# Performance work log

Hardware: AMD Instinct MI355X
Metric: run time of the kernel (lower is better)

## Reference

```python
import math
import jax, jax.numpy as jnp
from jax import lax

D_MODEL = 1024
BATCH = 16
SEQ = 2048
DEPTH = 2

GRID_W = 64
CTX_LEN = 256
ROPE_THETA = 10000.0
NORM_EPS = 1e-6
SUBLN_EPS = 1e-5
LN_EPS = 1e-5
Q_BLOCK = 128

A_GROUPS = 8
A_WIDTH = D_MODEL // 2
A_GROUP_DIM = A_WIDTH // A_GROUPS
A_CHUNK = 128

B_HEADS = 4
B_HEAD_DIM = 64
B_V_DIM = 2 * B_HEAD_DIM
B_WIDTH = B_HEADS * B_V_DIM
B_QK = B_HEADS * 2 * B_HEAD_DIM

EVEN_IN = 3 * A_WIDTH + 2 * B_QK + 2 * B_WIDTH
EVEN_MIX = A_WIDTH + B_WIDTH
EVEN_SPLITS = (A_WIDTH, 2 * A_WIDTH, 3 * A_WIDTH, 3 * A_WIDTH + B_QK,
               3 * A_WIDTH + 2 * B_QK, 3 * A_WIDTH + 2 * B_QK + B_WIDTH)

C_HEADS = 8
C_NOPE = 128
C_ROPE = 64
C_V = 128
C_Q_RANK = 256
C_KV_RANK = 128
C_WIDTH = C_HEADS * C_V
ODD_IN = C_Q_RANK + C_KV_RANK + C_ROPE + C_WIDTH
ODD_SPLITS = (C_Q_RANK, C_Q_RANK + C_KV_RANK, C_Q_RANK + C_KV_RANK + C_ROPE)

N_EVEN = (DEPTH + 1) // 2
N_ODD = DEPTH // 2


F32 = jnp.float32


def rms_norm(x, w, eps=NORM_EPS):
    xf = x.astype(F32)
    y = xf * lax.rsqrt(jnp.mean(xf * xf, axis=-1, keepdims=True) + eps)
    return (y * w.astype(F32)).astype(x.dtype)


def layer_norm(x, w, b, eps=LN_EPS):
    xf = x.astype(F32)
    mu = jnp.mean(xf, axis=-1, keepdims=True)
    xc = xf - mu
    y = xc * lax.rsqrt(jnp.mean(xc * xc, axis=-1, keepdims=True) + eps)
    return (y * w.astype(F32) + b.astype(F32)).astype(x.dtype)


def adaln_terms(cond, w_ada, b_ada):
    m = jax.nn.silu(cond) @ w_ada + b_ada
    return jnp.split(m, 3, axis=-1)


def axial_rope_tables(seq, dim):
    rows = seq // GRID_W
    row = jnp.repeat(jnp.arange(rows), GRID_W).astype(F32)
    col = jnp.tile(jnp.arange(GRID_W), rows).astype(F32)
    half = dim // 2
    inv = ROPE_THETA ** (-jnp.arange(0, half, 2, dtype=F32) / half)
    ang_r = row[:, None] * inv[None, :]
    ang_c = col[:, None] * inv[None, :]
    ang = jnp.concatenate([ang_r, ang_r, ang_c, ang_c], axis=-1)
    return jnp.cos(ang), jnp.sin(ang)


def apply_rope(x, cos, sin):
    extra = x.ndim - 3
    shp = (1, cos.shape[0]) + (1,) * extra + (cos.shape[1],)
    c = cos.reshape(shp)
    s = sin.reshape(shp)
    seg = x.reshape(x.shape[:-1] + (2, 2, x.shape[-1] // 4))
    rot = jnp.concatenate([-seg[..., 1:, :], seg[..., :1, :]], axis=-2).reshape(x.shape)
    return (x.astype(F32) * c + rot.astype(F32) * s).astype(x.dtype)


def sweep_query_blocks(fn, q):
    b, s = q.shape[0], q.shape[1]
    nb = s // Q_BLOCK
    qb = jnp.moveaxis(q.reshape((b, nb, Q_BLOCK) + q.shape[2:]), 1, 0)
    ob = lax.map(fn, qb)
    return jnp.moveaxis(ob, 0, 1).reshape((b, s) + ob.shape[3:])


def spatial_gating(u, v, w_s, b_s, ln_w, ln_b):
    bsz, length, _ = v.shape
    vn = layer_norm(v, ln_w, ln_b)
    vc = vn.reshape(bsz, length // A_CHUNK, A_CHUNK, A_GROUPS, A_GROUP_DIM)
    mixed = jnp.einsum('gpq,bnqgd->bnpgd', w_s, vc) + b_s.T[None, None, :, :, None]
    return u * mixed.reshape(bsz, length, A_WIDTH)


def diff_attn_core(q, k, v, lam):
    s = jnp.einsum('bqhmd,bkhmd->bhmqk', q, k).astype(F32) * (B_HEAD_DIM ** -0.5)
    p = jax.nn.softmax(s, axis=-1)
    a = p[:, :, 0] - lam * p[:, :, 1]
    return jnp.einsum('bhqk,bkhd->bqhd', a.astype(v.dtype), v)


def mla_core(q, k, v):
    s = jnp.einsum('bqhd,bkhd->bhqk', q, k).astype(F32) * ((C_NOPE + C_ROPE) ** -0.5)
    p = jax.nn.softmax(s, axis=-1)
    return jnp.einsum('bhqk,bkhd->bqhd', p.astype(v.dtype), v)


def even_mixer(xl, xc, need_ctx, li, w_in, w_s, b_s, ln_w, ln_b, lq1, lk1, lq2, lk2, subln_w, w_out):
    bsz, seq, _ = xl.shape
    clen = xc.shape[1]
    cos, sin = axial_rope_tables(seq, B_HEAD_DIM)
    lam_init = 0.8 - 0.6 * math.exp(-0.3 * li)
    lam = (jnp.exp(jnp.sum(lq1.astype(F32) * lk1.astype(F32)))
           - jnp.exp(jnp.sum(lq2.astype(F32) * lk2.astype(F32))) + lam_init)

    au_l, av_l, az_l, bq_l, bk_l, bv_l, bz_l = jnp.split(xl @ w_in, EVEN_SPLITS, axis=-1)
    au_c, av_c, az_c, bq_c, bk_c, bv_c, bz_c = jnp.split(xc @ w_in, EVEN_SPLITS, axis=-1)

    def a_branch(u, v, z):
        return spatial_gating(jax.nn.gelu(u, approximate=False), jax.nn.gelu(v, approximate=False),
                              w_s, b_s, ln_w, ln_b) * jax.nn.silu(z)

    def b_post(o, z, length):
        o = rms_norm(o, subln_w, SUBLN_EPS) * (1.0 - lam_init)
        return o.reshape(bsz, length, B_WIDTH) * jax.nn.silu(z)

    qk_shape_l = (bsz, seq, B_HEADS, 2, B_HEAD_DIM)
    qk_shape_c = (bsz, clen, B_HEADS, 2, B_HEAD_DIM)
    q_l = apply_rope(bq_l.reshape(qk_shape_l), cos, sin)
    k_l = apply_rope(bk_l.reshape(qk_shape_l), cos, sin)
    v_l = bv_l.reshape(bsz, seq, B_HEADS, B_V_DIM)
    k_c = bk_c.reshape(qk_shape_c)
    v_c = bv_c.reshape(bsz, clen, B_HEADS, B_V_DIM)
    k_all = jnp.concatenate([k_c, k_l], axis=1)
    v_all = jnp.concatenate([v_c, v_l], axis=1)

    ob_l = sweep_query_blocks(lambda qb: diff_attn_core(qb, k_all, v_all, lam), q_l)
    out_l = jnp.concatenate([a_branch(au_l, av_l, az_l), b_post(ob_l, bz_l, seq)], axis=-1) @ w_out

    out_c = None
    if need_ctx:
        q_c = bq_c.reshape(qk_shape_c)
        ob_c = diff_attn_core(q_c, k_c, v_c, lam)
        out_c = jnp.concatenate([a_branch(au_c, av_c, az_c), b_post(ob_c, bz_c, clen)], axis=-1) @ w_out
    return out_l, out_c


def odd_mixer(xl, xc, need_ctx, w_in, q_norm_w, wq_b, kv_norm_w, wkv_b, w_out):
    bsz, seq, _ = xl.shape
    clen = xc.shape[1]
    cos, sin = axial_rope_tables(seq, C_ROPE)

    cq_l, ckv_l, kr_l, z_l = jnp.split(xl @ w_in, ODD_SPLITS, axis=-1)
    cq_c, ckv_c, kr_c, z_c = jnp.split(xc @ w_in, ODD_SPLITS, axis=-1)

    def queries(cq, length):
        q = (rms_norm(cq, q_norm_w) @ wq_b).reshape(bsz, length, C_HEADS, C_NOPE + C_ROPE)
        return q[..., :C_NOPE], q[..., C_NOPE:]

    def keys_values(ckv, k_rope, length):
        kv = (rms_norm(ckv, kv_norm_w) @ wkv_b).reshape(bsz, length, C_HEADS, C_NOPE + C_V)
        k_rope_h = jnp.broadcast_to(k_rope[:, :, None, :], (bsz, length, C_HEADS, C_ROPE))
        return jnp.concatenate([kv[..., :C_NOPE], k_rope_h], axis=-1), kv[..., C_NOPE:]

    qn_l, qr_l = queries(cq_l, seq)
    q_l = jnp.concatenate([qn_l, apply_rope(qr_l, cos, sin)], axis=-1)
    kr_l_rot = apply_rope(kr_l[:, :, None, :], cos, sin)[:, :, 0, :]
    k_l, v_l = keys_values(ckv_l, kr_l_rot, seq)
    k_c, v_c = keys_values(ckv_c, kr_c, clen)
    k_all = jnp.concatenate([k_c, k_l], axis=1)
    v_all = jnp.concatenate([v_c, v_l], axis=1)

    o_l = sweep_query_blocks(lambda qb: mla_core(qb, k_all, v_all), q_l)
    out_l = (o_l.reshape(bsz, seq, C_WIDTH) * jax.nn.silu(z_l)) @ w_out

    out_c = None
    if need_ctx:
        qn_c, qr_c = queries(cq_c, clen)
        q_c = jnp.concatenate([qn_c, qr_c], axis=-1)
        o_c = mla_core(q_c, k_c, v_c)
        out_c = (o_c.reshape(bsz, clen, C_WIDTH) * jax.nn.silu(z_c)) @ w_out
    return out_l, out_c


def setup_inputs(seed: int = 0) -> dict:
    key = jax.random.key(seed)
    ks = jax.random.split(key, 32)
    nrm = jax.random.normal
    D = D_MODEL
    return {
        'x': nrm(ks[0], (BATCH, SEQ, D), F32),
        'c': nrm(ks[1], (BATCH, D), F32),
        'ctx': nrm(ks[2], (BATCH, CTX_LEN, D), F32),
        'c_ctx': nrm(ks[3], (D,), F32),
        'norm_w': 1.0 + 0.02 * nrm(ks[4], (DEPTH, D), F32),
        'ada_w': 0.5 * D ** -0.5 * nrm(ks[5], (DEPTH, D, 3 * D), F32),
        'ada_b': 0.01 * nrm(ks[6], (DEPTH, 3 * D), F32),
        'even_w_in': D ** -0.5 * nrm(ks[7], (N_EVEN, D, EVEN_IN), F32),
        'a_ws': A_CHUNK ** -0.5 * nrm(ks[8], (N_EVEN, A_GROUPS, A_CHUNK, A_CHUNK), F32),
        'a_bs': 1.0 + 0.02 * nrm(ks[9], (N_EVEN, A_GROUPS, A_CHUNK), F32),
        'a_ln_w': 1.0 + 0.02 * nrm(ks[10], (N_EVEN, A_WIDTH), F32),
        'a_ln_b': 0.01 * nrm(ks[11], (N_EVEN, A_WIDTH), F32),
        'b_lq1': 0.1 * nrm(ks[12], (N_EVEN, B_HEAD_DIM), F32),
        'b_lk1': 0.1 * nrm(ks[13], (N_EVEN, B_HEAD_DIM), F32),
        'b_lq2': 0.1 * nrm(ks[14], (N_EVEN, B_HEAD_DIM), F32),
        'b_lk2': 0.1 * nrm(ks[15], (N_EVEN, B_HEAD_DIM), F32),
        'b_subln_w': 1.0 + 0.02 * nrm(ks[16], (N_EVEN, B_V_DIM), F32),
        'even_w_out': EVEN_MIX ** -0.5 * nrm(ks[17], (N_EVEN, EVEN_MIX, D), F32),
        'odd_w_in': D ** -0.5 * nrm(ks[18], (N_ODD, D, ODD_IN), F32),
        'c_q_norm_w': 1.0 + 0.02 * nrm(ks[19], (N_ODD, C_Q_RANK), F32),
        'c_wq_b': C_Q_RANK ** -0.5 * nrm(ks[20], (N_ODD, C_Q_RANK, C_HEADS * (C_NOPE + C_ROPE)), F32),
        'c_kv_norm_w': 1.0 + 0.02 * nrm(ks[21], (N_ODD, C_KV_RANK), F32),
        'c_wkv_b': C_KV_RANK ** -0.5 * nrm(ks[22], (N_ODD, C_KV_RANK, C_HEADS * (C_NOPE + C_V)), F32),
        'odd_w_out': C_WIDTH ** -0.5 * nrm(ks[23], (N_ODD, C_WIDTH, D), F32),
        'final_w': 1.0 + 0.02 * nrm(ks[24], (D,), F32),
    }


def reference(x, c, ctx, c_ctx, norm_w, ada_w, ada_b, even_w_in, a_ws, a_bs, a_ln_w, a_ln_b,
              b_lq1, b_lk1, b_lq2, b_lk2, b_subln_w, even_w_out, odd_w_in, c_q_norm_w, c_wq_b,
              c_kv_norm_w, c_wkv_b, odd_w_out, final_w):
    h_lat, h_ctx = x, ctx
    for li in range(DEPTH):
        need_ctx = li < DEPTH - 1
        shift_l, scale_l, gate_l = adaln_terms(c, ada_w[li], ada_b[li])
        shift_c, scale_c, gate_c = adaln_terms(c_ctx, ada_w[li], ada_b[li])
        xl = rms_norm(h_lat, norm_w[li]) * (1.0 + scale_l[:, None, :]) + shift_l[:, None, :]
        xc = rms_norm(h_ctx, norm_w[li]) * (1.0 + scale_c) + shift_c
        if li % 2 == 0:
            e = li // 2
            out_l, out_c = even_mixer(xl, xc, need_ctx, li, even_w_in[e], a_ws[e], a_bs[e],
                                      a_ln_w[e], a_ln_b[e], b_lq1[e], b_lk1[e], b_lq2[e], b_lk2[e],
                                      b_subln_w[e], even_w_out[e])
        else:
            o = li // 2
            out_l, out_c = odd_mixer(xl, xc, need_ctx, odd_w_in[o], c_q_norm_w[o], c_wq_b[o],
                                     c_kv_norm_w[o], c_wkv_b[o], odd_w_out[o])
        h_lat = h_lat + gate_l[:, None, :] * out_l
        if need_ctx:
            h_ctx = h_ctx + gate_c * out_c
    return rms_norm(h_lat, final_w)
```

## Files before the change

### kernel.hip

```cpp
#include <hip/hip_runtime.h>
#include <hip/hip_cooperative_groups.h>
#include <cstdio>
namespace cg = cooperative_groups;

#ifndef ATT_SD0
#define ATT_SD0 2
#endif
#ifndef ONE_LAUNCH
#define ONE_LAUNCH 1
#endif

typedef unsigned short bf16_t;
typedef short bf16x8 __attribute__((ext_vector_type(8)));
typedef short s16x4 __attribute__((ext_vector_type(4)));
typedef float f32x16 __attribute__((ext_vector_type(16)));
typedef float f32x4 __attribute__((ext_vector_type(4)));
typedef unsigned u32x4 __attribute__((ext_vector_type(4)));
typedef unsigned u32x2 __attribute__((ext_vector_type(2)));
#define DEVI __device__ __forceinline__
#define SBAR() __builtin_amdgcn_sched_barrier(0)
DEVI int tidx(int wv) { int l; asm volatile("v_mbcnt_lo_u32_b32 %0, -1, 0\n\tv_mbcnt_hi_u32_b32 %0, -1, %0" : "=v"(l)); return (wv << 6) | l; }

constexpr int NLAT = 32768, NCTX = 4096, NTOK = 36864, KVL = 2304;
constexpr int LDS_BYTES = 147456, LDS_SS = 139264;
// ... 55 lines not shown
    const int jf = (r & 3) + 8 * (r >> 2) + 4 * hi;
    const float2 cs = tab[pos * 16 + jf];
    const float a = v[r], b = v[r + 8];
    v[r] = a * cs.x - b * cs.y; v[r + 8] = b * cs.x + a * cs.y;
  }
}
DEVI void store4(bf16_t* dst, const f32x16& v, int rg) {
  u32x2 pk = {cvtpk(v[rg * 4 + 0], v[rg * 4 + 1]), cvtpk(v[rg * 4 + 2], v[rg * 4 + 3])};
  *reinterpret_cast<u32x2*>(dst) = pk;
}

#define PG8_LAS __attribute__((address_space(3)))
constexpr int HTB = 128 * 64 * 2;
DEVI int lds_byte(int r, int c) { const int st = (r >> 4) * 2 + (c >> 5), rr = r & 15, cc = c & 31, ob = rr * 64 + cc * 2; return st * 1024 + (ob ^ (((ob >> 9) & 1) << 5)); }
DEVI void stage_rc(int b, int& R, int& C) { const int st = b / 1024, sb = b % 1024, swz = sb ^ (((sb >> 9) & 1) << 5); R = (st >> 1) * 16 + swz / 64; C = (st & 1) * 32 + (swz % 64) / 2; }
struct Unit { int pm, pn; };
struct Sched {
  int nN, nmain, ntotal, xpm0, xpn, boff = 0;
  DEVI bool next(int i, Unit& u) const {
    const int it = (int)blockIdx.x - boff + i * (int)gridDim.x; if (it < 0 || it >= ntotal) return false;
    if (it < nmain) { const int xcd = it & 7, jx = it >> 3; u.pm = (jx / nN) * 8 + xcd; u.pn = jx % nN; } else { u.pm = xpm0 + (it - nmain); u.pn = xpn; }
    return true;
  }
};
template <class Epi>
DEVI void gemm_phase(int wv, PG8_LAS unsigned char* lds, const bf16_t* gA, const bf16_t* gBt, const int K, const Sched& S, const Epi& E) {
  const int tid = tidx(wv), wid = __builtin_amdgcn_readfirstlane(tid >> 6), lane = tid & 63, wr = wid >> 2, wc = wid & 3, fr = lane & 15, fq = lane >> 4;
  const int nt = K / 64;
  unsigned voffA[2], voffB[2];
#pragma unroll
  for (int i = 0; i < 2; ++i) { int R, C; stage_rc(tid * 16 + i * 8192, R, C); voffA[i] = (unsigned)(R * K + C) * 2u; voffB[i] = voffA[i]; }
  const size_t kstep = (size_t)(64 * 2);
  const size_t hstep = (size_t)128 * K * 2;
  const size_t tstep = 2 * hstep;
  const unsigned ldsw = (unsigned)wid * 1024u;
  const int aoff = lds_byte(wr * 64 + fr, fq * 8), boff = lds_byte(wc * 32 + fr, fq * 8);
#define PG8_SA(b, h) (((b) * 2 + (h)) * HTB)
#define PG8_SB(b, h) ((4 + (b) * 2 + (h)) * HTB)
#define PG8_STAGE(bufoff, gbase, voff) do { _Pragma("unroll") for (int _i = 0; _i < 2; ++_i) \
    __builtin_amdgcn_global_load_lds((const unsigned*)((const char*)(gbase) + (voff)[_i]), (PG8_LAS unsigned*)(lds + (bufoff) + ldsw + _i * 8192), 16, 0, 0); } while (0)
#define PG8_LDA(dst, b, h) do { _Pragma("unroll") for (int m = 0; m < 4; ++m) _Pragma("unroll") for (int k = 0; k < 2; ++k) dst[m][k] = *(const PG8_LAS bf16x8*)(lds + PG8_SA(b, h) + aoff + m * 2048 + k * 1024); } while (0)
#define PG8_LDB(dst, b, h) do { _Pragma("unroll") for (int n = 0; n < 2; ++n) _Pragma("unroll") for (int k = 0; k < 2; ++k) dst[n][k] = *(const PG8_LAS bf16x8*)(lds + PG8_SB(b, h) + boff + n * 2048 + k * 1024); } while (0)
#define PG8_MMA(ai, bj, At, Bt) do { __builtin_amdgcn_s_setprio(1); _Pragma("unroll") for (int m = 0; m < 4; ++m) _Pragma("unroll") for (int n = 0; n < 2; ++n) _Pragma("unroll") for (int k = 0; k < 2; ++k) \
    acc[ai][bj][m][n] = __builtin_amdgcn_mfma_f32_16x16x32_bf16(Bt[n][k], At[m][k], acc[ai][bj][m][n], 0, 0, 0); __builtin_amdgcn_s_setprio(0); } while (0)
#define PG8_WAIT_V(n) asm volatile("s_waitcnt vmcnt(" #n ")" ::: "memory")
#define PG8_WAIT_L(n) asm volatile("s_waitcnt lgkmcnt(" #n ")" ::: "memory")
// ... 62 lines not shown
#undef PG8_SB
#undef PG8_STAGE
#undef PG8_LDA
#undef PG8_LDB
#undef PG8_MMA
#undef PG8_WAIT_V
#undef PG8_WAIT_L
#undef PG8_BAR
#undef PG8_SCHED
}

typedef f32x4 acc_t[2][2][4][2];
DEVI void token_info(int token, bool ctx, int& b, int& s, int& key) {
  if (!ctx) { b = token >> 11; s = token & 2047; key = 256 + s; } else { const int tc = token - NLAT; b = tc >> 8; s = 0; key = tc & 255; }
}
DEVI void rope_pair(f32x4& lo, f32x4& hi2, const float2* __restrict__ tab, int pos, int fq) {
  const f32x4 t0 = *reinterpret_cast<const f32x4*>(tab + pos * 16 + fq * 4), t1 = *reinterpret_cast<const f32x4*>(tab + pos * 16 + fq * 4 + 2);
  const float cs[4] = {t0[0], t0[2], t1[0], t1[2]}, sn[4] = {t0[1], t0[3], t1[1], t1[3]};
#pragma unroll
  for (int e = 0; e < 4; ++e) { const float a = lo[e], b = hi2[e]; lo[e] = a * cs[e] - b * sn[e]; hi2[e] = b * cs[e] + a * sn[e]; }
}
DEVI void st4(bf16_t* dst, const f32x4& v) { u32x2 pk = {cvtpk(v[0], v[1]), cvtpk(v[2], v[3])}; *reinterpret_cast<u32x2*>(dst) = pk; }

struct EpiL0In {
  bf16_t *U, *GV, *ZA, *ZB, *Q0, *K0, *V0; const float2* rope;
  DEVI void operator()(acc_t& acc, const Unit& u, int wr, int wc, int fr, int fq) const {
    const int col0 = u.pn * 256, type = col0 >> 9; const bool ctx = u.pm >= 128;
#pragma unroll
    for (int ai = 0; ai < 2; ++ai)
#pragma unroll
      for (int m = 0; m < 4; ++m) {
        const int token = u.pm * 256 + ai * 128 + wr * 64 + m * 16 + fr;
        int b, s, key; token_info(token, ctx, b, s, key);
#pragma unroll
        for (int bj = 0; bj < 2; ++bj) {
          const int nl = (col0 & 511) + bj * 128 + wc * 32;
          f32x4 v0 = acc[ai][bj][m][0], v1 = acc[ai][bj][m][1];
// ... 3 lines not shown
            for (int e = 0; e < 4; ++e) { v0[e] = gelu_f(v0[e]); v1[e] = gelu_f(v1[e]); }
            dst = (type == 0 ? U : GV) + (size_t)token * 512 + nl;
          } else if (type == 2 || type == 6) {
#pragma unroll
            for (int e = 0; e < 4; ++e) { v0[e] = silu_f(v0[e]); v1[e] = silu_f(v1[e]); }
            dst = (type == 2 ? ZA : ZB) + (size_t)token * 512 + nl;
          } else if (type == 3) {
            if (!ctx) rope_pair(v0, v1, rope, (wc & 1) ? (s & 63) : (s >> 6), fq);
            dst = Q0 + (size_t)token * 512 + nl;
          } else if (type == 4) {
            if (!ctx) rope_pair(v0, v1, rope, (wc & 1) ? (s & 63) : (s >> 6), fq);
            dst = K0 + ((size_t)(b * 4 + (nl >> 7)) * KVL + key) * 128 + (nl & 127);
          } else {
            dst = V0 + ((size_t)(b * 4 + (nl >> 7)) * KVL + key) * 128 + (nl & 127);
          }
          st4(dst + fq * 4, v0); st4(dst + 16 + fq * 4, v1);
        }
      }
  }
};

template <bool HASCTX> struct EpiOut {
  const float* src_lat; const float* src_ctx; float* dst_lat; float* dst_ctx; const float* ada;
  DEVI void operator()(acc_t& acc, const Unit& u, int wr, int wc, int fr, int fq) const {
    const int col0 = u.pn * 256;
#pragma unroll
    for (int ai = 0; ai < 2; ++ai)
#pragma unroll
      for (int m = 0; m < 4; ++m) {
        const int token = u.pm * 256 + ai * 128 + wr * 64 + m * 16 + fr;
        const float* src; float* dst; const float* gate;
        if (!HASCTX || token < NLAT) { src = src_lat + (size_t)token * 1024; dst = dst_lat + (size_t)token * 1024; gate = ada + (token >> 11) * 3072 + 2048; }
        else { const int tc = token - NLAT; src = src_ctx + (size_t)tc * 1024; dst = dst_ctx + (size_t)tc * 1024; gate = ada + 16 * 3072 + 2048; }
#pragma unroll
        for (int bj = 0; bj < 2; ++bj)
#pragma unroll
          for (int n = 0; n < 2; ++n) {
            const int c = col0 + bj * 128 + wc * 32 + n * 16 + fq * 4;
            const f32x4 xv = *reinterpret_cast<const f32x4*>(src + c), g = *reinterpret_cast<const f32x4*>(gate + c);
            *reinterpret_cast<f32x4*>(dst + c) = xv + g * acc[ai][bj][m][n];
          }
      }
  }
};

struct EpiL1In {
  bf16_t *CQ, *CKV, *K1, *Z1; float *RQ, *RKV; const float2* rope; float* ssb;
  DEVI void operator()(acc_t& acc, const Unit& u, int wr, int wc, int fr, int fq) const {
    const int col0 = u.pn * 256; const bool ctx = u.pm >= 128;
    float ss[2][4];
#pragma unroll
    for (int ai = 0; ai < 2; ++ai)
#pragma unroll
      for (int m = 0; m < 4; ++m) {
        ss[ai][m] = 0.f;
        const int token = u.pm * 256 + ai * 128 + wr * 64 + m * 16 + fr;
        int b, s, key; token_info(token, ctx, b, s, key);
#pragma unroll
        for (int bj = 0; bj < 2; ++bj) {
          const int nb = col0 + bj * 128 + wc * 32;
          f32x4 v0 = acc[ai][bj][m][0], v1 = acc[ai][bj][m][1];
          if (nb < 384) {
#pragma unroll
            for (int e = 0; e < 4; ++e) ss[ai][m] += v0[e] * v0[e] + v1[e] * v1[e];
            bf16_t* dst = nb < 256 ? CQ + (size_t)token * 256 + nb : CKV + (size_t)token * 128 + (nb - 256);
            st4(dst + fq * 4, v0); st4(dst + 16 + fq * 4, v1);
          } else if (nb < 448) {
            if (!ctx) rope_pair(v0, v1, rope, (nb >= 416) ? (s & 63) : (s >> 6), fq);
#pragma unroll
            for (int h = 0; h < 8; ++h) {
              bf16_t* dst = K1 + ((size_t)(b * 8 + h) * KVL + key) * 192 + 128 + (nb - 384);
              st4(dst + fq * 4, v0); st4(dst + 16 + fq * 4, v1);
            }
          } else if (nb < 1472) {
            if (!ctx) {
#pragma unroll
              for (int e = 0; e < 4; ++e) { v0[e] = silu_f(v0[e]); v1[e] = silu_f(v1[e]); }
              bf16_t* dst = Z1 + (size_t)token * 1024 + (nb - 448);
              st4(dst + fq * 4, v0); st4(dst + 16 + fq * 4, v1);
            }
          }
        }
      }
    if (u.pn <= 1) {
#pragma unroll
      for (int ai = 0; ai < 2; ++ai)
#pragma unroll
        for (int m = 0; m < 4; ++m) {
          float sv = ss[ai][m]; sv = xsum<16>(sv); sv = xsum<32>(sv);
          if (fq == 0) ssb[wc * 256 + ai * 128 + wr * 64 + m * 16 + fr] = sv;
        }
      asm volatile("s_waitcnt lgkmcnt(0)" ::: "memory"); __builtin_amdgcn_s_barrier(); asm volatile("" ::: "memory");
      const int lt = wc * 64 + fq * 16 + fr;
      if (lt < 128) {
// ... 8 lines not shown
struct EpiQ {
  bf16_t* Q1; const float* RQ; const float2* rope;
  DEVI void operator()(acc_t& acc, const Unit& u, int wr, int wc, int fr, int fq) const {
    const int col0 = u.pn * 256;
#pragma unroll
    for (int ai = 0; ai < 2; ++ai)
#pragma unroll
      for (int m = 0; m < 4; ++m) {
        const int token = u.pm * 256 + ai * 128 + wr * 64 + m * 16 + fr; const int s = token & 2047; const float rq = RQ[token];
#pragma unroll
        for (int bj = 0; bj < 2; ++bj) {
          const int n0 = col0 + bj * 128 + wc * 32; const int dd0 = n0 % 192;
          f32x4 v0 = acc[ai][bj][m][0] * rq, v1 = acc[ai][bj][m][1] * rq;
          if (dd0 >= 128) rope_pair(v0, v1, rope, (dd0 >= 160) ? (s & 63) : (s >> 6), fq);
          bf16_t* dst = Q1 + (size_t)token * 1536 + n0;
          st4(dst + fq * 4, v0); st4(dst + 16 + fq * 4, v1);
        }
      }
  }
};

struct EpiKV {
  bf16_t *K1, *V1; const float* RKV;
  DEVI void operator()(acc_t& acc, const Unit& u, int wr, int wc, int fr, int fq) const {
    const int col0 = u.pn * 256; const bool ctx = u.pm >= 128;
#pragma unroll
    for (int ai = 0; ai < 2; ++ai)
#pragma unroll
      for (int m = 0; m < 4; ++m) {
        const int token = u.pm * 256 + ai * 128 + wr * 64 + m * 16 + fr; const float rk = RKV[token];
        int b, s, key; token_info(token, ctx, b, s, key);
#pragma unroll
        for (int bj = 0; bj < 2; ++bj) {
          const int nb = col0 + bj * 128 + wc * 32; const int h = nb >> 8, dd = nb & 255;
          const f32x4 v0 = acc[ai][bj][m][0] * rk, v1 = acc[ai][bj][m][1] * rk;
          bf16_t* dst = dd < 128 ? K1 + ((size_t)(b * 8 + h) * KVL + key) * 192 + dd : V1 + ((size_t)(b * 8 + h) * KVL + key) * 128 + (dd - 128);
          st4(dst + fq * 4, v0); st4(dst + 16 + fq * 4, v1);
        }
      }
  }
};

template <int SCID> struct ScaleOf { static constexpr float v = SCID == 0 ? 0.125f : 0.07216878364870322f; };
constexpr float THR = 8.f;
template <int KW> DEVI int kswz(int row, int colB) { return row * (KW * 2 + 16) + colB; }
DEVI int v_st(int k, int c) { const int kk = (k & ~0xC) | ((k & 4) << 1) | ((k & 8) >> 1); return ((kk >> 3) * 4 + (c >> 5)) * 512 + ((kk & 7) * 32 + (c & 31)) * 2; }
DEVI int v_rd_base(int lane) { return ((lane & 3) << 3) | (((lane >> 2) & 3) << 6) | (((lane >> 4) & 1) << 5) | (((lane >> 5) & 1) << 8); }
constexpr int v_rd_off(int d0, int ks, int half) { return d0 * 512 + ks * 4096 + half * 2048; }
template <int OFF> DEVI s16x4 tr_read(int vb) { s16x4 r; asm volatile("ds_read_b64_tr_b16 %0, %1 offset:%2" : "=&v"(r) : "v"(vb), "i"(OFF) : "memory"); return r; }

template <int SCID>
DEVI void partialSM(f32x16& p0, f32x16& p1, float& m_reg, float& mn, float& alpha) {
// ... 244 lines not shown
  SBAR(); qkt<KW, NQ, QL>(pB0, pB1, K_lds + SHM_K, qr, kcol0, r32, hi, ql);
  finishSM(pA0, pA1, alA, l_reg, pa0, pa1, pa2, pa3); SBAR();
  pv_d0(o, vb0, pa0, pa1, pa2, pa3); partialSM<SCID>(pB0, pB1, m_reg, mnB, alB);
  RESC(alB);
  finishSM(pB0, pB1, alB, l_reg, pa0, pa1, pa2, pa3); SBAR();
  pv_d0(o, vb0 + SHM_V, pa0, pa1, pa2, pa3);
  __syncthreads();
  l_out = l_reg;
#undef KDMA
#undef VLOAD
#undef VWRITE
#undef VMW
#undef RESC
}

DEVI void attn0_item(int wv, const Params& p, int token0, int b, int h, int nkeys, char* lds) {
  const int tid = tidx(wv), wid = tid >> 6, lane = tid & 63, r32 = lane & 31, hi = lane >> 5, m = wid >> 2, wl = wid & 3;
  const bf16_t* Q0 = (const bf16_t*)(p.ws + OFF_Q0); const bf16_t* K0 = (const bf16_t*)(p.ws + OFF_K0); const bf16_t* V0 = (const bf16_t*)(p.ws + OFF_V0);
  const bf16_t* ZB = (const bf16_t*)(p.ws + OFF_ZB); bf16_t* MIX = (bf16_t*)(p.ws + OFF_MIX);
  const bf16_t* Qw = Q0 + (size_t)(token0 + wl * 32 + r32) * 512 + h * 128 + m * 64 + hi * 8;
  const size_t kvo = (size_t)(b * 4 + h) * KVL * 128;
  f32x16 o[4]; float l;
  attn_core_dma<128, 4, 0, 0>(wv, Qw, K0 + kvo, V0 + kvo, m * 64, nkeys >> 6, lds, o, l);
  float* li_l = (float*)(lds + 32768 + 2 * 64 * 272) + wid * 64;
  if (hi == 0) li_l[r32] = l;
  asm volatile("s_waitcnt lgkmcnt(0)" ::: "memory");
  float rli[16];
#pragma unroll
  for (int r = 0; r < 16; ++r) rli[r] = __builtin_amdgcn_rcpf(li_l[crow(r, hi)]);
  float t1 = p.b_lq1[lane] * p.b_lk1[lane], t2 = p.b_lq2[lane] * p.b_lk2[lane];
  t1 = wave_sum(t1); t2 = wave_sum(t2);
  const float lam = __expf(t1) - __expf(t2) + 0.2f;
  __syncthreads();
  float* xch = (float*)lds;
  if (m == 1) {
#pragma unroll
    for (int r = 0; r < 16; ++r)
#pragma unroll
// ... 18 lines not shown
        const float val = a[d0] * rstd * sw4[d0] * bf2f(ZB[(size_t)token * 512 + h * 128 + d]);
        MIX[(size_t)token * 1024 + 512 + h * 128 + d] = f2bf(val);
      }
    }
  }
  __syncthreads();
}

DEVI void attn1_item(int wv, const Params& p, int b, int h, int qb, char* lds) {
  const int tid = tidx(wv), wid = tid >> 6, lane = tid & 63, r32 = lane & 31, hi = lane >> 5;
  const bf16_t* Q1 = (const bf16_t*)(p.ws + OFF_Q1); const bf16_t* K1 = (const bf16_t*)(p.ws + OFF_K1); const bf16_t* V1 = (const bf16_t*)(p.ws + OFF_V1);
  const bf16_t* Z1 = (const bf16_t*)(p.ws + OFF_Z1); bf16_t* MIX = (bf16_t*)(p.ws + OFF_MIX);
  const int token0 = b * 2048 + qb * 256;
  const bf16_t* Qw = Q1 + (size_t)(token0 + wid * 32 + r32) * 1536 + h * 192 + hi * 8;
  f32x16 o[4]; float l;
  attn_core_dma<192, 12, 1, 4>(wv, Qw, K1 + (size_t)(b * 8 + h) * KVL * 192, V1 + (size_t)(b * 8 + h) * KVL * 128, 0, KVL / 64, lds, o, l);
  float* li_l = (float*)(lds + 32768 + 2 * 64 * 400) + wid * 64;
  if (hi == 0) li_l[r32] = l;
  asm volatile("s_waitcnt lgkmcnt(0)" ::: "memory");
#pragma unroll
  for (int r = 0; r < 16; ++r) {
    const int cr = crow(r, hi); const float rl = __builtin_amdgcn_rcpf(li_l[cr]); const int token = token0 + wid * 32 + cr;
#pragma unroll
    for (int d0 = 0; d0 < 4; ++d0) {
      const int d = h * 128 + d0 * 32 + r32;
      MIX[(size_t)token * 1024 + d] = f2bf(o[d0][r] * rl * bf2f(Z1[(size_t)token * 1024 + d]));
    }
  }
  __syncthreads();
}

// ... 126 lines not shown
    } else {
      float2* tab = (float2*)(p.ws + OFF_ROPE);
      for (int e = tid; e < 1024; e += 512) {
        const int pos = e >> 4, j = e & 15;
        const float inv = exp2f(-(float)j * (13.287712379549449f / 16.f));
        const float ang = (float)pos * inv;
        const float nrev = rintf(ang * 0.15915494309189535f);
        float rr = fmaf(-nrev, 6.2831855f, ang); rr = fmaf(-nrev, -1.7484555e-7f, rr);
        tab[e] = make_float2(__cosf(rr), __sinf(rr));
      }
    }
    __syncthreads();
  }
}

DEVI void norm_mod(int wv, const float* src_lat, const float* src_ctx, const float* __restrict__ nw, const float* __restrict__ ada, bf16_t* X,
                   int row_lo, int row_hi, int vb, int nvb) {
  const int tid_ = tidx(wv); const int wid = tid_ >> 6, lane = tid_ & 63;
  for (int row0 = row_lo + (vb * 8 + wid) * 2; row0 < row_hi; row0 += nvb * 16) {
    f32x4 v[2][4]; float ss[2];
#pragma unroll
    for (int q = 0; q < 2; ++q) {
      const int row = row0 + q;
      const float* src = row < NLAT ? src_lat + (size_t)row * 1024 : src_ctx + (size_t)(row - NLAT) * 1024;
      ss[q] = 0.f;
#pragma unroll
      for (int i = 0; i < 4; ++i) v[q][i] = *reinterpret_cast<const f32x4*>(src + i * 256 + lane * 4);
    }
#pragma unroll
    for (int q = 0; q < 2; ++q) {
#pragma unroll
      for (int i = 0; i < 4; ++i) ss[q] += v[q][i][0] * v[q][i][0] + v[q][i][1] * v[q][i][1] + v[q][i][2] * v[q][i][2] + v[q][i][3] * v[q][i][3];
      ss[q] = wave_sum(ss[q]);
    }
#pragma unroll
    for (int q = 0; q < 2; ++q) {
      const int row = row0 + q;
      const float* ad = ada + (row < NLAT ? (row >> 11) : 16) * 3072;
      const float r = rsqrtf(ss[q] * (1.f / 1024.f) + 1e-6f);
#pragma unroll
      for (int i = 0; i < 4; ++i) {
        const int c = i * 256 + lane * 4;
        const f32x4 w = *reinterpret_cast<const f32x4*>(nw + c), sh = *reinterpret_cast<const f32x4*>(ad + c), scl = *reinterpret_cast<const f32x4*>(ad + 1024 + c);
        float o[4];
#pragma unroll
        for (int e = 0; e < 4; ++e) o[e] = v[q][i][e] * r * w[e] * (1.f + scl[e]) + sh[e];
        u32x2 pk = {cvtpk(o[0], o[1]), cvtpk(o[2], o[3])};
        *reinterpret_cast<u32x2*>(X + (size_t)row * 1024 + c) = pk;
      }
    }
  }
}

DEVI void final_norm(int wv, float* out, const float* __restrict__ fw) {
  const int tid_ = tidx(wv); const int wid = tid_ >> 6, lane = tid_ & 63;
  for (int row0 = (blockIdx.x * 8 + wid) * 2; row0 < NLAT; row0 += gridDim.x * 16) {
    f32x4 v[2][4]; float ss[2];
#pragma unroll
    for (int q = 0; q < 2; ++q) {
      ss[q] = 0.f;
#pragma unroll
      for (int i = 0; i < 4; ++i) v[q][i] = *reinterpret_cast<const f32x4*>(out + (size_t)(row0 + q) * 1024 + i * 256 + lane * 4);
    }
#pragma unroll
    for (int q = 0; q < 2; ++q) {
#pragma unroll
      for (int i = 0; i < 4; ++i) ss[q] += v[q][i][0] * v[q][i][0] + v[q][i][1] * v[q][i][1] + v[q][i][2] * v[q][i][2] + v[q][i][3] * v[q][i][3];
      ss[q] = wave_sum(ss[q]);
    }
#pragma unroll
    for (int q = 0; q < 2; ++q) {
      const float r = rsqrtf(ss[q] * (1.f / 1024.f) + 1e-6f);
#pragma unroll
      for (int i = 0; i < 4; ++i) {
        const int c = i * 256 + lane * 4;
        const f32x4 w = *reinterpret_cast<const f32x4*>(fw + c);
        *reinterpret_cast<f32x4*>(out + (size_t)(row0 + q) * 1024 + c) = v[q][i] * r * w;
      }
    }
  }
}

typedef const __attribute__((address_space(4))) Params* KArgP;
DEVI void run_phase(int wv, KArgP pp, int ph, char* lds) {
#if defined(__HIP_DEVICE_COMPILE__)
  asm volatile("" : "+s"(pp));
  char* ws = pp->ws;
  const float2* rope = (const float2*)(ws + OFF_ROPE);
  const float* ada0 = (const float*)(ws + OFF_ADA); const float* ada1 = ada0 + 17 * 3072;
  bf16_t* X = (bf16_t*)(ws + OFF_X); bf16_t* MIX = (bf16_t*)(ws + OFF_MIX);
  const int G = gridDim.x, B = blockIdx.x;
  PG8_LAS unsigned char* ldsp = (PG8_LAS unsigned char*)lds;
  switch (ph) {
    case 0: { const Params p = *pp; phase0(wv, p, lds); } break;
    case 1: norm_mod(wv, pp->x, pp->ctx, pp->norm_w, ada0, X, 0, NTOK, B, G); break;
    case 2: {
      EpiL0In epi{(bf16_t*)(ws + OFF_U), (bf16_t*)(ws + OFF_GV), (bf16_t*)(ws + OFF_ZA), (bf16_t*)(ws + OFF_ZB), (bf16_t*)(ws + OFF_Q0), (bf16_t*)(ws + OFF_K0), (bf16_t*)(ws + OFF_V0), rope};
      gemm_phase(wv, ldsp, X, (const bf16_t*)(ws + OFF_W0IN), 1024, Sched{14, 144 * 14, 144 * 14, 0, 0}, epi);
    } break;
    case 3: { const Params p = *pp;
      for (int it = B; it < 1024 + 288 + 128; it += G) {
        if (it < 1024) {
          const int xcd = it & 7, slot = (it >> 3) & 31, rd = it >> 8;
          const int bh = rd * 16 + xcd * 2 + (slot >> 4), qb = slot & 15, b = bh >> 2, h = bh & 3;
          attn0_item(wv, p, b * 2048 + qb * 128, b, h, KVL, lds);
        } else if (it < 1024 + 288) abranch_item(wv, p, it - 1024, lds);
        else { const int i2 = it - 1312; const int b = i2 >> 3, h = (i2 >> 1) & 3, qb = i2 & 1; attn0_item(wv, p, NLAT + b * 256 + qb * 128, b, h, 256, lds); }
      }
    } break;
    case 4: {
      EpiOut<true> epi{pp->x, pp->ctx, pp->out, (float*)(ws + OFF_H1C), ada0};
      gemm_phase(wv, ldsp, MIX, (const bf16_t*)(ws + OFF_W0OUT), 1024, Sched{4, 144 * 4, 144 * 4, 0, 0}, epi);
    } break;
    case 5: {
      if (B >= G - 16) {
        const int cp = B - (G - 16);
        norm_mod(wv, pp->out, (const float*)(ws + OFF_H1C), pp->norm_w + 1024, ada1, X, NLAT + cp * 256, NLAT + cp * 256 + 256, 0, 1);
        asm volatile("s_waitcnt vmcnt(0)" ::: "memory"); __syncthreads();
        EpiL1In epi{(bf16_t*)(ws + OFF_CQ), (bf16_t*)(ws + OFF_CKV), (bf16_t*)(ws + OFF_K1), (bf16_t*)(ws + OFF_Z1), (float*)(ws + OFF_RQ), (float*)(ws + OFF_RKV), rope, (float*)(lds + LDS_SS)};
        gemm_phase(wv, ldsp, X, (const bf16_t*)(ws + OFF_W1IN), 1024, Sched{6, 0, 16, 128, 1, G - 16}, epi);
      } else norm_mod(wv, pp->out, (const float*)(ws + OFF_H1C), pp->norm_w + 1024, ada1, X, 0, NLAT, B, G - 16);
    } break;
    case 6: {
      EpiL1In epi{(bf16_t*)(ws + OFF_CQ), (bf16_t*)(ws + OFF_CKV), (bf16_t*)(ws + OFF_K1), (bf16_t*)(ws + OFF_Z1), (float*)(ws + OFF_RQ), (float*)(ws + OFF_RKV), rope, (float*)(lds + LDS_SS)};
      gemm_phase(wv, ldsp, X, (const bf16_t*)(ws + OFF_W1IN), 1024, Sched{6, 768, 768, 128, 1}, epi);
    } break;
    case 7: {
      EpiQ eq{(bf16_t*)(ws + OFF_Q1), (const float*)(ws + OFF_RQ), rope};
      EpiKV ek{(bf16_t*)(ws + OFF_K1), (bf16_t*)(ws + OFF_V1), (const float*)(ws + OFF_RKV)};
      gemm_phase(wv, ldsp, (const bf16_t*)(ws + OFF_CQ), (const bf16_t*)(ws + OFF_WQ), 256, Sched{6, 768, 768, 0, 0}, eq);
      gemm_phase(wv, ldsp, (const bf16_t*)(ws + OFF_CKV), (const bf16_t*)(ws + OFF_WKV), 128, Sched{8, 1152, 1152, 0, 0}, ek);
    } break;
    case 8: { const Params p = *pp;
      for (int it = B; it < 1024; it += G) {
        const int xcd = it & 7, slot = (it >> 3) & 31, rd = it >> 8;
        const int bh = rd * 32 + xcd * 4 + (slot >> 3), qb = slot & 7;
        attn1_item(wv, p, bh >> 3, bh & 7, qb, lds);
      }
    } break;
    case 9: {
      float* o_ = pp->out; EpiOut<false> epi{o_, o_, o_, o_, ada1};
      gemm_phase(wv, ldsp, MIX, (const bf16_t*)(ws + OFF_W1OUT), 1024, Sched{4, 128 * 4, 128 * 4, 0, 0}, epi);
    } break;
    case 10: final_norm(wv, pp->out, pp->final_w); break;
  }
#endif
}


#define XB_TMO      128
#define XB_XCNT(j)  (256  + 64 * (j))
#define XB_XSUB(j)  (1280 + 64 * (j))
#define XB_XGEN(j)  (2304 + 64 * (j))
#define XB_TOP      3328
#define XB_TOPGEN   3392
#define XCD_BAR_WORDS 3456
#define XB_SPIN_CAP (1u << 18)
#define LAS __attribute__((address_space(3)))
DEVI unsigned xb_ld(unsigned* p) { return __hip_atomic_load(p, __ATOMIC_RELAXED, __HIP_MEMORY_SCOPE_AGENT); }
// ... 106 lines not shown
```

Before: 2.110 ms.

## Permute GEMM B rows for 8-wide stores, defer residual adds, add pipelined attention core

The GEMM B-tile rows are loaded with a 32-row permutation, so each lane's accumulator holds 8 contiguous output columns. All epilogues now issue one 16-byte store instead of two 8-byte stores, and rope pairs are exchanged with permlane32_swap. The out-projection epilogues now write plain bf16 into X, and the gated residual add moves into the following norm_mod and final_norm passes, replacing fp32 read-modify-write epilogues. A new ping-pong attention core with separate wave-group barriers replaces the DMA core for both attention layers. The deferred residual rounds the mixer output to bf16 before it is added, and the new attention schedule adds synchronisation complexity.

```diff
diff --git a/kernel.hip b/kernel.hip
--- a/kernel.hip
+++ b/kernel.hip
@@ -93,6 +93,7 @@
 constexpr int HTB = 128 * 64 * 2;
 DEVI int lds_byte(int r, int c) { const int st = (r >> 4) * 2 + (c >> 5), rr = r & 15, cc = c & 31, ob = rr * 64 + cc * 2; return st * 1024 + (ob ^ (((ob >> 9) & 1) << 5)); }
 DEVI void stage_rc(int b, int& R, int& C) { const int st = b / 1024, sb = b % 1024, swz = sb ^ (((sb >> 9) & 1) << 5); R = (st >> 1) * 16 + swz / 64; C = (st & 1) * 32 + (swz % 64) / 2; }
+DEVI int perm32(int rho) { const int n = rho >> 4, i = rho & 15; return 8 * (i >> 2) + 4 * n + (i & 3); }
 struct Unit { int pm, pn; };
 struct Sched {
   int nN, nmain, ntotal, xpm0, xpn, boff = 0;
@@ -108,7 +109,7 @@
   const int nt = K / 64;
   unsigned voffA[2], voffB[2];
 #pragma unroll
-  for (int i = 0; i < 2; ++i) { int R, C; stage_rc(tid * 16 + i * 8192, R, C); voffA[i] = (unsigned)(R * K + C) * 2u; voffB[i] = voffA[i]; }
+  for (int i = 0; i < 2; ++i) { int R, C; stage_rc(tid * 16 + i * 8192, R, C); const int Rb = (R & ~31) + perm32(R & 31); voffA[i] = (unsigned)(R * K + C) * 2u; voffB[i] = (unsigned)(Rb * K + C) * 2u; }
   const size_t kstep = (size_t)(64 * 2);
   const size_t hstep = (size_t)128 * K * 2;
   const size_t tstep = 2 * hstep;
@@ -201,13 +202,23 @@
 DEVI void token_info(int token, bool ctx, int& b, int& s, int& key) {
   if (!ctx) { b = token >> 11; s = token & 2047; key = 256 + s; } else { const int tc = token - NLAT; b = tc >> 8; s = 0; key = tc & 255; }
 }
-DEVI void rope_pair(f32x4& lo, f32x4& hi2, const float2* __restrict__ tab, int pos, int fq) {
-  const f32x4 t0 = *reinterpret_cast<const f32x4*>(tab + pos * 16 + fq * 4), t1 = *reinterpret_cast<const f32x4*>(tab + pos * 16 + fq * 4 + 2);
-  const float cs[4] = {t0[0], t0[2], t1[0], t1[2]}, sn[4] = {t0[1], t0[3], t1[1], t1[3]};
-#pragma unroll
-  for (int e = 0; e < 4; ++e) { const float a = lo[e], b = hi2[e]; lo[e] = a * cs[e] - b * sn[e]; hi2[e] = b * cs[e] + a * sn[e]; }
-}
-DEVI void st4(bf16_t* dst, const f32x4& v) { u32x2 pk = {cvtpk(v[0], v[1]), cvtpk(v[2], v[3])}; *reinterpret_cast<u32x2*>(dst) = pk; }
+DEVI float swap32_partner(float v, bool upper) {
+  auto rr = __builtin_amdgcn_permlane32_swap(__float_as_uint(v), __float_as_uint(v), false, false);
+  return __uint_as_float(upper ? rr[0] : rr[1]);
+}
+DEVI void rope_pair(f32x4& v0, f32x4& v1, const float2* __restrict__ tab, int pos, int fq) {
+  const bool upper = fq >= 2;
+  const float2* t = tab + pos * 16 + (fq & 1) * 8;
+  const f32x4 t0 = *reinterpret_cast<const f32x4*>(t), t1 = *reinterpret_cast<const f32x4*>(t + 2), t2 = *reinterpret_cast<const f32x4*>(t + 4), t3 = *reinterpret_cast<const f32x4*>(t + 6);
+  const float cs[8] = {t0[0], t0[2], t1[0], t1[2], t2[0], t2[2], t3[0], t3[2]}, sn[8] = {t0[1], t0[3], t1[1], t1[3], t2[1], t2[3], t3[1], t3[3]};
+#pragma unroll
+  for (int e = 0; e < 4; ++e) {
+    const float p0 = swap32_partner(v0[e], upper), p1 = swap32_partner(v1[e], upper);
+    const float s0 = upper ? sn[e] : -sn[e], s1 = upper ? sn[4 + e] : -sn[4 + e];
+    v0[e] = v0[e] * cs[e] + p0 * s0; v1[e] = v1[e] * cs[4 + e] + p1 * s1;
+  }
+}
+DEVI void st8(bf16_t* dst, const f32x4& v0, const f32x4& v1) { u32x4 pk = {cvtpk(v0[0], v0[1]), cvtpk(v0[2], v0[3]), cvtpk(v1[0], v1[1]), cvtpk(v1[2], v1[3])}; *reinterpret_cast<u32x4*>(dst) = pk; }
 
 struct EpiL0In {
   bf16_t *U, *GV, *ZA, *ZB, *Q0, *K0, *V0; const float2* rope;
@@ -241,7 +252,7 @@
           } else {
             dst = V0 + ((size_t)(b * 4 + (nl >> 7)) * KVL + key) * 128 + (nl & 127);
           }
-          st4(dst + fq * 4, v0); st4(dst + 16 + fq * 4, v1);
+          st8(dst + fq * 8, v0, v1);
         }
       }
   }
@@ -263,10 +274,25 @@
         for (int bj = 0; bj < 2; ++bj)
 #pragma unroll
           for (int n = 0; n < 2; ++n) {
-            const int c = col0 + bj * 128 + wc * 32 + n * 16 + fq * 4;
+            const int c = col0 + bj * 128 + wc * 32 + fq * 8 + n * 4;
             const f32x4 xv = *reinterpret_cast<const f32x4*>(src + c), g = *reinterpret_cast<const f32x4*>(gate + c);
             *reinterpret_cast<f32x4*>(dst + c) = xv + g * acc[ai][bj][m][n];
           }
+      }
+  }
+};
+
+struct EpiPlain {
+  bf16_t* O;
+  DEVI void operator()(acc_t& acc, const Unit& u, int wr, int wc, int fr, int fq) const {
+    const int col0 = u.pn * 256;
+#pragma unroll
+    for (int ai = 0; ai < 2; ++ai)
+#pragma unroll
+      for (int m = 0; m < 4; ++m) {
+        const int token = u.pm * 256 + ai * 128 + wr * 64 + m * 16 + fr;
+#pragma unroll
+        for (int bj = 0; bj < 2; ++bj) st8(O + (size_t)token * 1024 + col0 + bj * 128 + wc * 32 + fq * 8, acc[ai][bj][m][0], acc[ai][bj][m][1]);
       }
   }
 };
@@ -291,20 +317,20 @@
 #pragma unroll
             for (int e = 0; e < 4; ++e) ss[ai][m] += v0[e] * v0[e] + v1[e] * v1[e];
             bf16_t* dst = nb < 256 ? CQ + (size_t)token * 256 + nb : CKV + (size_t)token * 128 + (nb - 256);
-            st4(dst + fq * 4, v0); st4(dst + 16 + fq * 4, v1);
+            st8(dst + fq * 8, v0, v1);
           } else if (nb < 448) {
             if (!ctx) rope_pair(v0, v1, rope, (nb >= 416) ? (s & 63) : (s >> 6), fq);
 #pragma unroll
             for (int h = 0; h < 8; ++h) {
               bf16_t* dst = K1 + ((size_t)(b * 8 + h) * KVL + key) * 192 + 128 + (nb - 384);
-              st4(dst + fq * 4, v0); st4(dst + 16 + fq * 4, v1);
+              st8(dst + fq * 8, v0, v1);
             }
           } else if (nb < 1472) {
             if (!ctx) {
 #pragma unroll
               for (int e = 0; e < 4; ++e) { v0[e] = silu_f(v0[e]); v1[e] = silu_f(v1[e]); }
               bf16_t* dst = Z1 + (size_t)token * 1024 + (nb - 448);
-              st4(dst + fq * 4, v0); st4(dst + 16 + fq * 4, v1);
+              st8(dst + fq * 8, v0, v1);
             }
           }
         }
@@ -343,7 +369,7 @@
           f32x4 v0 = acc[ai][bj][m][0] * rq, v1 = acc[ai][bj][m][1] * rq;
           if (dd0 >= 128) rope_pair(v0, v1, rope, (dd0 >= 160) ? (s & 63) : (s >> 6), fq);
           bf16_t* dst = Q1 + (size_t)token * 1536 + n0;
-          st4(dst + fq * 4, v0); st4(dst + 16 + fq * 4, v1);
+          st8(dst + fq * 8, v0, v1);
         }
       }
   }
@@ -364,7 +390,7 @@
           const int nb = col0 + bj * 128 + wc * 32; const int h = nb >> 8, dd = nb & 255;
           const f32x4 v0 = acc[ai][bj][m][0] * rk, v1 = acc[ai][bj][m][1] * rk;
           bf16_t* dst = dd < 128 ? K1 + ((size_t)(b * 8 + h) * KVL + key) * 192 + dd : V1 + ((size_t)(b * 8 + h) * KVL + key) * 128 + (dd - 128);
-          st4(dst + fq * 4, v0); st4(dst + 16 + fq * 4, v1);
+          st8(dst + fq * 8, v0, v1);
         }
       }
   }
@@ -639,6 +665,80 @@
 #undef RESC
 }
 
+template <int KW, int NQ, int SCID, int QL>
+DEVI void attn_core_pp(int wv, const bf16_t* __restrict__ Qw, const bf16_t* __restrict__ Kh, const bf16_t* __restrict__ Vh, int kcol0, int NT, char* lds,
+                       f32x16 (&o)[4], float& l_out) {
+  constexpr int SHM_V = 64 * 128 * 2, KCH = KW / 8 + 1, SHM_K = 64 * KCH * 16, KR = (64 * KCH) / 512;
+  static_assert(64 * KCH - KR * 512 == 64, "remainder must be one wave");
+  const int tid = tidx(wv), wid = tid >> 6, lane = tid & 63, r32 = lane & 31, hi = lane >> 5;
+  const int g = __builtin_amdgcn_readfirstlane(wid >> 2);
+  char* V_lds = lds; char* K_lds = lds + 2 * SHM_V;
+  float* al_l = (float*)(lds + 2 * SHM_V + 2 * SHM_K) + wid * 64 + 32;
+  float m_reg = -1e30f, l_reg = 0;
+#pragma unroll
+  for (int d = 0; d < 4; ++d)
+#pragma unroll
+    for (int r = 0; r < 16; ++r) o[d][r] = 0.f;
+  bf16x8 qr[NQ - QL + (QL ? 1 : 0)];
+#pragma unroll
+  for (int d0 = 0; d0 < NQ - QL; ++d0) qr[d0] = *reinterpret_cast<const bf16x8*>(Qw + d0 * 16);
+  char* ql = lds + 2 * SHM_V + 2 * SHM_K + 2048 + (wid * 32 + r32) * 144 + hi * 16;
+  if constexpr (QL > 0) {
+#pragma unroll
+    for (int d0 = NQ - QL; d0 < NQ; ++d0) *reinterpret_cast<bf16x8*>(ql + (d0 - (NQ - QL)) * 32) = *reinterpret_cast<const bf16x8*>(Qw + d0 * 16);
+  }
+  const int vb0 = (int)(uintptr_t)V_lds + v_rd_base(lane);
+  unsigned koff[KR + 1], voff[2];
+#pragma unroll
+  for (int i = 0; i <= KR; ++i) { const int c = tid + 512 * i; const int row = c / KCH; int ch = c - row * KCH; ch = ch == KCH - 1 ? KCH - 2 : ch; koff[i] = (unsigned)(row * KW + ch * 8) * 2u; }
+#pragma unroll
+  for (int i = 0; i < 2; ++i) { const int q = tid + 512 * i; const int st = q >> 5, kk = (st >> 2) * 8 + ((q >> 2) & 7), c = (st & 3) * 32 + (q & 3) * 8;
+    const int k = (kk & ~0xC) | ((kk & 4) << 1) | ((kk & 8) >> 1); voff[i] = (unsigned)(k * 128 + c) * 2u; }
+  const unsigned ldsw = (unsigned)__builtin_amdgcn_readfirstlane(wid) * 1024u;
+#define KDMA(k0, b) do { const char* _g = (const char*)(Kh + (size_t)(k0) * KW); PG8_LAS unsigned char* _l = (PG8_LAS unsigned char*)(K_lds + (b) * SHM_K) + ldsw; \
+    _Pragma("unroll") for (int _i = 0; _i < KR; ++_i) __builtin_amdgcn_global_load_lds((const unsigned*)(_g + koff[_i]), (PG8_LAS unsigned*)(_l + _i * 8192), 16, 0, 0); \
+    if (wid == 0) __builtin_amdgcn_global_load_lds((const unsigned*)(_g + koff[KR]), (PG8_LAS unsigned*)(_l + KR * 8192), 16, 0, 0); } while (0)
+#define VDMA(k0, b) do { const char* _g = (const char*)(Vh + (size_t)(k0) * 128); PG8_LAS unsigned char* _l = (PG8_LAS unsigned char*)(V_lds + (b) * SHM_V) + ldsw; \
+    _Pragma("unroll") for (int _i = 0; _i < 2; ++_i) __builtin_amdgcn_global_load_lds((const unsigned*)(_g + voff[_i]), (PG8_LAS unsigned*)(_l + _i * 8192), 16, 0, 0); } while (0)
+#define VMW() asm volatile("s_waitcnt vmcnt(0)" ::: "memory")
+#define PBAR() do { asm volatile("" ::: "memory"); __builtin_amdgcn_s_barrier(); asm volatile("" ::: "memory"); } while (0)
+#define RESC(a) do { if (__any((a) < 1.f)) { if (hi == 0) al_l[r32] = (a); asm volatile("s_waitcnt lgkmcnt(0)" ::: "memory"); \
+    _Pragma("unroll") for (int _d = 0; _d < 4; ++_d) _Pragma("unroll") for (int _r = 0; _r < 16; ++_r) o[_d][_r] *= al_l[crow(_r, hi)]; } } while (0)
+  f32x16 pA0, pA1, pB0, pB1; float mn, al; bf16x8 pa0, pa1, pa2, pa3;
+  KDMA(0, 0); KDMA(64, 1); VMW(); __syncthreads();
+  qkt<KW, NQ, QL>(pA0, pA1, K_lds, qr, kcol0, r32, hi, ql);
+  PBAR();
+  if (g == 1) PBAR();
+  for (int j = 0; j < NT; j += 2) {
+    SBAR(); if (j + 2 < NT) KDMA((j + 2) * 64, 0); VDMA(j * 64, 0); SBAR();
+    qkt<KW, NQ, QL>(pB0, pB1, K_lds + SHM_K, qr, kcol0, r32, hi, ql);
+    if (j > 0) pv_d0(o, vb0 + SHM_V, pa0, pa1, pa2, pa3);
+    if (g == 1) VMW();
+    PBAR(); SBAR();
+    partialSM<SCID>(pA0, pA1, m_reg, mn, al); RESC(al); finishSM(pA0, pA1, al, l_reg, pa0, pa1, pa2, pa3);
+    if (g == 0) VMW();
+    PBAR(); SBAR();
+    if (j + 3 < NT) KDMA((j + 3) * 64, 1);
+    VDMA((j + 1) * 64, 1); SBAR();
+    if (j + 2 < NT) qkt<KW, NQ, QL>(pA0, pA1, K_lds, qr, kcol0, r32, hi, ql);
+    pv_d0(o, vb0, pa0, pa1, pa2, pa3);
+    if (g == 1) VMW();
+    PBAR(); SBAR();
+    partialSM<SCID>(pB0, pB1, m_reg, mn, al); RESC(al); finishSM(pB0, pB1, al, l_reg, pa0, pa1, pa2, pa3);
+    if (g == 0) VMW();
+    PBAR(); SBAR();
+  }
+  pv_d0(o, vb0 + SHM_V, pa0, pa1, pa2, pa3);
+  if (g == 0) PBAR();
+  __syncthreads();
+  l_out = l_reg;
+#undef KDMA
+#undef VDMA
+#undef VMW
+#undef PBAR
+#undef RESC
+}
+
 DEVI void attn0_item(int wv, const Params& p, int token0, int b, int h, int nkeys, char* lds) {
   const int tid = tidx(wv), wid = tid >> 6, lane = tid & 63, r32 = lane & 31, hi = lane >> 5, m = wid >> 2, wl = wid & 3;
   const bf16_t* Q0 = (const bf16_t*)(p.ws + OFF_Q0); const bf16_t* K0 = (const bf16_t*)(p.ws + OFF_K0); const bf16_t* V0 = (const bf16_t*)(p.ws + OFF_V0);
@@ -646,7 +746,7 @@
   const bf16_t* Qw = Q0 + (size_t)(token0 + wl * 32 + r32) * 512 + h * 128 + m * 64 + hi * 8;
   const size_t kvo = (size_t)(b * 4 + h) * KVL * 128;
   f32x16 o[4]; float l;
-  attn_core_dma<128, 4, 0, 0>(wv, Qw, K0 + kvo, V0 + kvo, m * 64, nkeys >> 6, lds, o, l);
+  attn_core_pp<128, 4, 0, 0>(wv, Qw, K0 + kvo, V0 + kvo, m * 64, nkeys >> 6, lds, o, l);
   float* li_l = (float*)(lds + 32768 + 2 * 64 * 272) + wid * 64;
   if (hi == 0) li_l[r32] = l;
   asm volatile("s_waitcnt lgkmcnt(0)" ::: "memory");
@@ -695,7 +795,7 @@
   const int token0 = b * 2048 + qb * 256;
   const bf16_t* Qw = Q1 + (size_t)(token0 + wid * 32 + r32) * 1536 + h * 192 + hi * 8;
   f32x16 o[4]; float l;
-  attn_core_dma<192, 12, 1, 4>(wv, Qw, K1 + (size_t)(b * 8 + h) * KVL * 192, V1 + (size_t)(b * 8 + h) * KVL * 128, 0, KVL / 64, lds, o, l);
+  attn_core_pp<192, 12, 1, 4>(wv, Qw, K1 + (size_t)(b * 8 + h) * KVL * 192, V1 + (size_t)(b * 8 + h) * KVL * 128, 0, KVL / 64, lds, o, l);
   float* li_l = (float*)(lds + 32768 + 2 * 64 * 400) + wid * 64;
   if (hi == 0) li_l[r32] = l;
   asm volatile("s_waitcnt lgkmcnt(0)" ::: "memory");
@@ -852,18 +952,37 @@
   }
 }
 
+template <bool RES>
 DEVI void norm_mod(int wv, const float* src_lat, const float* src_ctx, const float* __restrict__ nw, const float* __restrict__ ada, bf16_t* X,
-                   int row_lo, int row_hi, int vb, int nvb) {
+                   int row_lo, int row_hi, int vb, int nvb, const float* __restrict__ ada_prev = nullptr, float* hdst_lat = nullptr, float* hdst_ctx = nullptr) {
   const int tid_ = tidx(wv); const int wid = tid_ >> 6, lane = tid_ & 63;
   for (int row0 = row_lo + (vb * 8 + wid) * 2; row0 < row_hi; row0 += nvb * 16) {
-    f32x4 v[2][4]; float ss[2];
+    f32x4 v[2][4]; u32x2 ov[2][4]; float ss[2];
 #pragma unroll
     for (int q = 0; q < 2; ++q) {
       const int row = row0 + q;
       const float* src = row < NLAT ? src_lat + (size_t)row * 1024 : src_ctx + (size_t)(row - NLAT) * 1024;
       ss[q] = 0.f;
 #pragma unroll
-      for (int i = 0; i < 4; ++i) v[q][i] = *reinterpret_cast<const f32x4*>(src + i * 256 + lane * 4);
+      for (int i = 0; i < 4; ++i) {
+        v[q][i] = *reinterpret_cast<const f32x4*>(src + i * 256 + lane * 4);
+        if constexpr (RES) ov[q][i] = *reinterpret_cast<const u32x2*>(X + (size_t)row * 1024 + i * 256 + lane * 4);
+      }
+    }
+    if constexpr (RES) {
+#pragma unroll
+      for (int q = 0; q < 2; ++q) {
+        const int row = row0 + q;
+        const float* gp = ada_prev + (row < NLAT ? (row >> 11) : 16) * 3072 + 2048;
+        float* hd = row < NLAT ? hdst_lat + (size_t)row * 1024 : hdst_ctx + (size_t)(row - NLAT) * 1024;
+#pragma unroll
+        for (int i = 0; i < 4; ++i) {
+          const int c = i * 256 + lane * 4;
+          const f32x4 g = *reinterpret_cast<const f32x4*>(gp + c);
+          v[q][i][0] += g[0] * bflo(ov[q][i][0]); v[q][i][1] += g[1] * bfhi(ov[q][i][0]); v[q][i][2] += g[2] * bflo(ov[q][i][1]); v[q][i][3] += g[3] * bfhi(ov[q][i][1]);
+          *reinterpret_cast<f32x4*>(hd + c) = v[q][i];
+        }
+      }
     }
 #pragma unroll
     for (int q = 0; q < 2; ++q) {
@@ -890,20 +1009,28 @@
   }
 }
 
-DEVI void final_norm(int wv, float* out, const float* __restrict__ fw) {
+DEVI void final_norm(int wv, float* out, const float* __restrict__ fw, const bf16_t* __restrict__ O1, const float* __restrict__ ada1) {
   const int tid_ = tidx(wv); const int wid = tid_ >> 6, lane = tid_ & 63;
   for (int row0 = (blockIdx.x * 8 + wid) * 2; row0 < NLAT; row0 += gridDim.x * 16) {
-    f32x4 v[2][4]; float ss[2];
+    f32x4 v[2][4]; u32x2 ov[2][4]; float ss[2];
 #pragma unroll
     for (int q = 0; q < 2; ++q) {
       ss[q] = 0.f;
 #pragma unroll
-      for (int i = 0; i < 4; ++i) v[q][i] = *reinterpret_cast<const f32x4*>(out + (size_t)(row0 + q) * 1024 + i * 256 + lane * 4);
+      for (int i = 0; i < 4; ++i) {
+        v[q][i] = *reinterpret_cast<const f32x4*>(out + (size_t)(row0 + q) * 1024 + i * 256 + lane * 4);
+        ov[q][i] = *reinterpret_cast<const u32x2*>(O1 + (size_t)(row0 + q) * 1024 + i * 256 + lane * 4);
+      }
     }
 #pragma unroll
     for (int q = 0; q < 2; ++q) {
-#pragma unroll
-      for (int i = 0; i < 4; ++i) ss[q] += v[q][i][0] * v[q][i][0] + v[q][i][1] * v[q][i][1] + v[q][i][2] * v[q][i][2] + v[q][i][3] * v[q][i][3];
+      const float* gp = ada1 + ((row0 + q) >> 11) * 3072 + 2048;
+#pragma unroll
+      for (int i = 0; i < 4; ++i) {
+        const f32x4 g = *reinterpret_cast<const f32x4*>(gp + i * 256 + lane * 4);
+        v[q][i][0] += g[0] * bflo(ov[q][i][0]); v[q][i][1] += g[1] * bfhi(ov[q][i][0]); v[q][i][2] += g[2] * bflo(ov[q][i][1]); v[q][i][3] += g[3] * bfhi(ov[q][i][1]);
+        ss[q] += v[q][i][0] * v[q][i][0] + v[q][i][1] * v[q][i][1] + v[q][i][2] * v[q][i][2] + v[q][i][3] * v[q][i][3];
+      }
       ss[q] = wave_sum(ss[q]);
     }
 #pragma unroll
@@ -931,7 +1058,7 @@
   PG8_LAS unsigned char* ldsp = (PG8_LAS unsigned char*)lds;
   switch (ph) {
     case 0: { const Params p = *pp; phase0(wv, p, lds); } break;
-    case 1: norm_mod(wv, pp->x, pp->ctx, pp->norm_w, ada0, X, 0, NTOK, B, G); break;
+    case 1: norm_mod<false>(wv, pp->x, pp->ctx, pp->norm_w, ada0, X, 0, NTOK, B, G); break;
     case 2: {
       EpiL0In epi{(bf16_t*)(ws + OFF_U), (bf16_t*)(ws + OFF_GV), (bf16_t*)(ws + OFF_ZA), (bf16_t*)(ws + OFF_ZB), (bf16_t*)(ws + OFF_Q0), (bf16_t*)(ws + OFF_K0), (bf16_t*)(ws + OFF_V0), rope};
       gemm_phase(wv, ldsp, X, (const bf16_t*)(ws + OFF_W0IN), 1024, Sched{14, 144 * 14, 144 * 14, 0, 0}, epi);
@@ -947,17 +1074,17 @@
       }
     } break;
     case 4: {
-      EpiOut<true> epi{pp->x, pp->ctx, pp->out, (float*)(ws + OFF_H1C), ada0};
+      EpiPlain epi{X};
       gemm_phase(wv, ldsp, MIX, (const bf16_t*)(ws + OFF_W0OUT), 1024, Sched{4, 144 * 4, 144 * 4, 0, 0}, epi);
     } break;
     case 5: {
       if (B >= G - 16) {
         const int cp = B - (G - 16);
-        norm_mod(wv, pp->out, (const float*)(ws + OFF_H1C), pp->norm_w + 1024, ada1, X, NLAT + cp * 256, NLAT + cp * 256 + 256, 0, 1);
+        norm_mod<true>(wv, pp->x, pp->ctx, pp->norm_w + 1024, ada1, X, NLAT + cp * 256, NLAT + cp * 256 + 256, 0, 1, ada0, pp->out, (float*)(ws + OFF_H1C));
         asm volatile("s_waitcnt vmcnt(0)" ::: "memory"); __syncthreads();
         EpiL1In epi{(bf16_t*)(ws + OFF_CQ), (bf16_t*)(ws + OFF_CKV), (bf16_t*)(ws + OFF_K1), (bf16_t*)(ws + OFF_Z1), (float*)(ws + OFF_RQ), (float*)(ws + OFF_RKV), rope, (float*)(lds + LDS_SS)};
         gemm_phase(wv, ldsp, X, (const bf16_t*)(ws + OFF_W1IN), 1024, Sched{6, 0, 16, 128, 1, G - 16}, epi);
-      } else norm_mod(wv, pp->out, (const float*)(ws + OFF_H1C), pp->norm_w + 1024, ada1, X, 0, NLAT, B, G - 16);
+      } else norm_mod<true>(wv, pp->x, pp->ctx, pp->norm_w + 1024, ada1, X, 0, NLAT, B, G - 16, ada0, pp->out, (float*)(ws + OFF_H1C));
     } break;
     case 6: {
       EpiL1In epi{(bf16_t*)(ws + OFF_CQ), (bf16_t*)(ws + OFF_CKV), (bf16_t*)(ws + OFF_K1), (bf16_t*)(ws + OFF_Z1), (float*)(ws + OFF_RQ), (float*)(ws + OFF_RKV), rope, (float*)(lds + LDS_SS)};
@@ -977,10 +1104,10 @@
       }
     } break;
     case 9: {
-      float* o_ = pp->out; EpiOut<false> epi{o_, o_, o_, o_, ada1};
+      EpiPlain epi{X};
       gemm_phase(wv, ldsp, MIX, (const bf16_t*)(ws + OFF_W1OUT), 1024, Sched{4, 128 * 4, 128 * 4, 0, 0}, epi);
     } break;
-    case 10: final_norm(wv, pp->out, pp->final_w); break;
+    case 10: final_norm(wv, pp->out, pp->final_w, X, ada1); break;
   }
 #endif
 }
```

Measured after the change: 1.972 ms. 1.07x faster.
